# Optimization experiments

Hardware: AMD Instinct MI355X
Metric: run time of the kernel (lower is better)

The kernel has to match this reference:

```python
import math
import jax, jax.numpy as jnp
from jax import lax
import numpy as np

D_MODEL = 2048
BATCH = 2
SEQ = 4096
DEPTH = 1
DEC_BATCH = 128
DEC_SEQ = 4
PAST_LEN = 16384

N_META = 16
WINDOW = 128
BLOCK = 128
A_HEADS = 16
A_KV_HEADS = 4
A_GROUP = A_HEADS // A_KV_HEADS
A_HEAD_DIM = 64
A_ROT_DIM = A_HEAD_DIM // 4
A_ROPE_THETA = 500000.0
A_WIDTH = A_HEADS * A_HEAD_DIM
A_KV_WIDTH = A_KV_HEADS * A_HEAD_DIM
R_HEADS = 8
R_KEY_DIM = 128
R_VAL_DIM = 256
R_QK_WIDTH = R_HEADS * R_KEY_DIM
R_V_WIDTH = R_HEADS * R_VAL_DIM
R_ROPE_THETA = 10000.0
R_CHUNK = 128
EPS = 1e-6
GN_EPS = 1e-5
NEG_INF = -1e30
SPLITS = (A_WIDTH, A_KV_WIDTH, A_KV_WIDTH, A_WIDTH, R_QK_WIDTH, R_QK_WIDTH, R_V_WIDTH, R_V_WIDTH, D_MODEL, D_MODEL)
SPLIT_POINTS = tuple(int(s) for s in np.cumsum(SPLITS)[:-1])
IN_WIDTH = sum(SPLITS)


def rms_norm(x, g):
    xf = x.astype(jnp.float32)
    y = xf * lax.rsqrt(jnp.mean(xf * xf, axis=-1, keepdims=True) + EPS) * g.astype(jnp.float32)
    return y.astype(x.dtype)


def rope(x, pos, rot_dim, theta):
    half = rot_dim // 2
    inv = jnp.exp(-math.log(theta) * 2.0 * jnp.arange(half, dtype=jnp.float32) / rot_dim)
    ang = pos.astype(jnp.float32)[:, None] * inv[None, :]
    cos = jnp.cos(ang)[:, None, :]
    sin = jnp.sin(ang)[:, None, :]
    xf = x[..., :rot_dim].astype(jnp.float32)
    x1, x2 = xf[..., :half], xf[..., half:]
    rot = jnp.concatenate([x1 * cos - x2 * sin, x2 * cos + x1 * sin], axis=-1).astype(x.dtype)
    return jnp.concatenate([rot, x[..., rot_dim:]], axis=-1)


def layer_inputs(h, pos, norm_g, w_in, q_g, k_g):
    b, t = h.shape[0], h.shape[1]
    u = jnp.einsum('btd,de->bte', rms_norm(h, norm_g), w_in)
    qa, ka, va, za, qr, kr, vr, zr, ga, gr = jnp.split(u, SPLIT_POINTS, axis=-1)
    qa = rope(rms_norm(qa.reshape(b, t, A_HEADS, A_HEAD_DIM), q_g), pos, A_ROT_DIM, A_ROPE_THETA)
    qa = qa.reshape(b, t, A_KV_HEADS, A_GROUP, A_HEAD_DIM)
    ka = rope(rms_norm(ka.reshape(b, t, A_KV_HEADS, A_HEAD_DIM), k_g), pos, A_ROT_DIM, A_ROPE_THETA)
    va = va.reshape(b, t, A_KV_HEADS, A_HEAD_DIM)
    qr = rope(qr.reshape(b, t, R_HEADS, R_KEY_DIM), pos, R_KEY_DIM, R_ROPE_THETA).astype(jnp.float32)
    kr = (rope(kr.reshape(b, t, R_HEADS, R_KEY_DIM), pos, R_KEY_DIM, R_ROPE_THETA).astype(jnp.float32)
          * (R_KEY_DIM ** -0.5))
    vr = vr.reshape(b, t, R_HEADS, R_VAL_DIM).astype(jnp.float32)
    return (qa, ka, va), (qr, kr, vr), (za, zr, ga, gr)


def sink_attend(q, k, v, mask, sink):
    s = jnp.einsum('...qhgd,...khd->...hgqk', q, k).astype(jnp.float32) * (A_HEAD_DIM ** -0.5)
    s = jnp.where(mask, s, NEG_INF)
    sk = sink.astype(jnp.float32)[:, :, None, None]
    m = jnp.maximum(jnp.max(s, axis=-1, keepdims=True), sk)
    p = jnp.exp(s - m)
    p = p / (jnp.sum(p, axis=-1, keepdims=True) + jnp.exp(sk - m))
    o = jnp.einsum('...hgqk,...khd->...qhgd', p.astype(v.dtype), v)
    return o.reshape(o.shape[:-3] + (A_WIDTH,))


def retention_chunk(S, q, k, v, lg):
    S = S.astype(jnp.float32)
    c = q.shape[1]
    idx = jnp.arange(c, dtype=jnp.float32)
    rel = idx[:, None] - idx[None, :]
    decay = jnp.where(rel >= 0, jnp.exp(jnp.maximum(rel, 0.0)[None] * lg[:, None, None]), 0.0)
    inner = jnp.einsum('bihd,bjhd->bhij', q, k) * decay
    o = jnp.einsum('bhij,bjhe->bihe', inner, v)
    o = o + jnp.einsum('bihd,bhde->bihe', q, S) * jnp.exp((idx[:, None] + 1.0) * lg[None, :])[..., None]
    wk = jnp.exp((c - 1.0 - idx)[:, None] * lg[None, :])
    S_new = jnp.exp(c * lg)[:, None, None] * S + jnp.einsum('bjhd,bjhe->bhde', k * wk[..., None], v)
    return o, S_new


def retention_scan(S0, q, k, v, lg):
    b, t, h = q.shape[0], q.shape[1], q.shape[2]
    n = t // R_CHUNK

    def to_chunks(a):
        return a.reshape(b, n, R_CHUNK, h, a.shape[-1]).swapaxes(0, 1)

    def step(S, qkv):
        o, S = retention_chunk(S, qkv[0], qkv[1], qkv[2], lg)
        return S, o

    S, o = lax.scan(step, S0, (to_chunks(q), to_chunks(k), to_chunks(v)))
    return o.swapaxes(0, 1).reshape(b, t, h, R_VAL_DIM), S


def merge_out(o_a, o_r, gates, gn_g, gn_b, w_pa, w_pr, w_o):
    za, zr, ga, gr = gates
    mu = jnp.mean(o_r, axis=-1, keepdims=True)
    var = jnp.mean(jnp.square(o_r - mu), axis=-1, keepdims=True)
    o_r = ((o_r - mu) * lax.rsqrt(var + GN_EPS)).reshape(o_r.shape[:-2] + (R_V_WIDTH,))
    o_r = (o_r * gn_g.astype(jnp.float32) + gn_b.astype(jnp.float32)).astype(zr.dtype)
    y_a = (o_a * jax.nn.silu(za)) @ w_pa
    y_r = (o_r * jax.nn.silu(zr)) @ w_pr
    return (jax.nn.sigmoid(ga) * y_a + jax.nn.sigmoid(gr) * y_r) @ w_o


def setup_inputs(seed: int = 0) -> dict:
    key = jax.random.key(seed)
    ks = jax.random.split(key, 18)
    win_buf = min(WINDOW, PAST_LEN)
    f = jnp.float32
    nrm = jax.random.normal
    return {
        "x_prompt": nrm(ks[0], (BATCH, SEQ, D_MODEL), f),
        "x_sample": nrm(ks[1], (DEC_BATCH, DEC_SEQ, D_MODEL), f),
        "cache_win_k": nrm(ks[2], (DEPTH, DEC_BATCH, win_buf, A_KV_HEADS, A_HEAD_DIM), f),
        "cache_win_v": nrm(ks[3], (DEPTH, DEC_BATCH, win_buf, A_KV_HEADS, A_HEAD_DIM), f),
        "state_ret": 0.5 * nrm(ks[4], (DEPTH, DEC_BATCH, R_HEADS, R_KEY_DIM, R_VAL_DIM), f),
        "meta_tokens": nrm(ks[5], (N_META, D_MODEL), f),
        "norm_gain": 1.0 + 0.02 * nrm(ks[6], (DEPTH, D_MODEL), f),
        "w_in": nrm(ks[7], (DEPTH, D_MODEL, IN_WIDTH), f) * D_MODEL ** -0.5,
        "q_norm_gain": 1.0 + 0.02 * nrm(ks[8], (DEPTH, A_HEAD_DIM), f),
        "k_norm_gain": 1.0 + 0.02 * nrm(ks[9], (DEPTH, A_HEAD_DIM), f),
        "attn_sinks": 0.5 * nrm(ks[10], (DEPTH, A_HEADS), f),
        "ret_gn_gain": 1.0 + 0.02 * nrm(ks[11], (DEPTH, R_V_WIDTH), f),
        "ret_gn_bias": 0.02 * nrm(ks[12], (DEPTH, R_V_WIDTH), f),
        "w_branch_attn": nrm(ks[13], (DEPTH, A_WIDTH, D_MODEL), f) * A_WIDTH ** -0.5,
        "w_branch_ret": nrm(ks[14], (DEPTH, R_V_WIDTH, D_MODEL), f) * R_V_WIDTH ** -0.5,
        "w_out": nrm(ks[15], (DEPTH, D_MODEL, D_MODEL), f) * D_MODEL ** -0.5,
    }


def reference(x_prompt, x_sample, cache_win_k, cache_win_v, state_ret, meta_tokens, norm_gain, w_in,
              q_norm_gain, k_norm_gain, attn_sinks, ret_gn_gain, ret_gn_bias, w_branch_attn,
              w_branch_ret, w_out):
    lg = jnp.asarray(np.log(1.0 - np.exp(np.linspace(np.log(1.0 / 32), np.log(1.0 / 512), R_HEADS)))
                     .astype(np.float32))
    b_p, t_p = x_prompt.shape[0], x_prompt.shape[1]
    b_s, t_s = x_sample.shape[0], x_sample.shape[1]
    win_buf = cache_win_k.shape[2]
    nb = t_p // BLOCK

    pos_m = jnp.arange(N_META)
    pos_p = N_META + jnp.arange(t_p)
    pos_s = PAST_LEN + jnp.arange(t_s)

    mask_m = jnp.tril(jnp.ones((N_META, N_META), bool))
    qi = jnp.arange(BLOCK)[:, None]
    kj = jnp.arange(2 * BLOCK)[None, :] - BLOCK
    band = (kj <= qi) & (kj > qi - WINDOW)
    band = band[None] & ((jnp.arange(nb)[:, None, None] * BLOCK + kj[None]) >= 0)
    mask_p = jnp.concatenate([jnp.ones((nb, BLOCK, N_META), bool), band], axis=-1)[None, :, None, None]
    kpos = jnp.concatenate([PAST_LEN - win_buf + jnp.arange(win_buf), pos_s])
    band_s = ((kpos[None] <= pos_s[:, None]) & (kpos[None] > pos_s[:, None] - WINDOW)
              & (kpos[None] >= N_META))
    mask_s = jnp.concatenate([jnp.ones((t_s, N_META), bool), band_s], axis=-1)

    h_m = meta_tokens[None].astype(x_prompt.dtype)
    h_p = x_prompt
    h_s = x_sample
    wk_p, wv_p, rs_p, wk_s, wv_s, rs_s = [], [], [], [], [], []
    for l in range(DEPTH):
        sink = attn_sinks[l].reshape(A_KV_HEADS, A_GROUP)
        lw = (norm_gain[l], w_in[l], q_norm_gain[l], k_norm_gain[l])
        mw = (ret_gn_gain[l], ret_gn_bias[l], w_branch_attn[l], w_branch_ret[l], w_out[l])

        (qm, km, vm), (rqm, rkm, rvm), gm = layer_inputs(h_m, pos_m, *lw)
        o_am = sink_attend(qm, km, vm, mask_m, sink)
        o_rm, S_m = retention_chunk(jnp.zeros((1, R_HEADS, R_KEY_DIM, R_VAL_DIM), jnp.float32),
                                    rqm, rkm, rvm, lg)
        h_m_next = h_m + merge_out(o_am, o_rm, gm, *mw)

        (qp, kp, vp), (rqp, rkp, rvp), gp = layer_inputs(h_p, pos_p, *lw)
        qb = qp.reshape(b_p, nb, BLOCK, A_KV_HEADS, A_GROUP, A_HEAD_DIM)
        kb = kp.reshape(b_p, nb, BLOCK, A_KV_HEADS, A_HEAD_DIM)
        vb = vp.reshape(b_p, nb, BLOCK, A_KV_HEADS, A_HEAD_DIM)
        shp = (b_p, nb, N_META, A_KV_HEADS, A_HEAD_DIM)
        k_all = jnp.concatenate([jnp.broadcast_to(km[:, None], shp).astype(kb.dtype),
                                 jnp.concatenate([jnp.zeros_like(kb[:, :1]), kb[:, :-1]], axis=1), kb], axis=2)
        v_all = jnp.concatenate([jnp.broadcast_to(vm[:, None], shp).astype(vb.dtype),
                                 jnp.concatenate([jnp.zeros_like(vb[:, :1]), vb[:, :-1]], axis=1), vb], axis=2)
        o_ap = sink_attend(qb, k_all, v_all, mask_p, sink).reshape(b_p, t_p, A_WIDTH)
        S0 = jnp.broadcast_to(S_m, (b_p, R_HEADS, R_KEY_DIM, R_VAL_DIM))
        o_rp, S_p = retention_scan(S0, rqp, rkp, rvp, lg)
        h_p = h_p + merge_out(o_ap, o_rp, gp, *mw)
        wk_p.append(kp[:, -win_buf:])
        wv_p.append(vp[:, -win_buf:])
        rs_p.append(S_p)

        (qs, ks_, vs), (rqs, rks, rvs), gs = layer_inputs(h_s, pos_s, *lw)
        kw = jnp.concatenate([cache_win_k[l].astype(ks_.dtype), ks_], axis=1)
        vw = jnp.concatenate([cache_win_v[l].astype(vs.dtype), vs], axis=1)
        shs = (b_s, N_META, A_KV_HEADS, A_HEAD_DIM)
        k_all_s = jnp.concatenate([jnp.broadcast_to(km[0], shs).astype(kw.dtype), kw], axis=1)
        v_all_s = jnp.concatenate([jnp.broadcast_to(vm[0], shs).astype(vw.dtype), vw], axis=1)
        o_as = sink_attend(qs, k_all_s, v_all_s, mask_s, sink)
        o_rs, S_s = retention_chunk(state_ret[l], rqs, rks, rvs, lg)
        h_s = h_s + merge_out(o_as, o_rs, gs, *mw)
        wk_s.append(kw[:, -win_buf:])
        wv_s.append(vw[:, -win_buf:])
        rs_s.append(S_s)

        h_m = h_m_next

    win_k_prompt = jnp.stack(wk_p)
    win_v_prompt = jnp.stack(wv_p)
    ret_prompt = jnp.stack(rs_p)
    win_k_sample = jnp.stack(wk_s)
    win_v_sample = jnp.stack(wv_s)
    ret_sample = jnp.stack(rs_s)
    return (h_p, h_s, win_k_prompt, win_v_prompt, ret_prompt, win_k_sample, win_v_sample, ret_sample)
```

## Files before the change

### kernel.hip

```cpp
#include <hip/hip_runtime.h>
#include <hip/hip_cooperative_groups.h>
#include <cstdio>
namespace cg = cooperative_groups;

#define LAS __attribute__((address_space(3)))
typedef unsigned short bf16_t;
typedef short bf16x8 __attribute__((ext_vector_type(8)));
typedef short bf16x4 __attribute__((ext_vector_type(4)));
typedef float f32x4 __attribute__((ext_vector_type(4)));
typedef float f32x2 __attribute__((ext_vector_type(2)));
typedef unsigned u32x4 __attribute__((ext_vector_type(4)));
typedef unsigned u32x2 __attribute__((ext_vector_type(2)));

constexpr int DM = 2048, NIN = 12800, MROWS = 8960, MR2 = 8704, TOKP = 8192, ROW_S = 8192, ROW_M = 8704;
constexpr int C_QA = 0, C_KA = 1024, C_VA = 1280, C_ZA = 1536, C_QR = 2560, C_KR = 3584, C_VR = 4608, C_ZR = 6656, C_GA = 8704, C_GR = 10752;
constexpr int UTP = 8960;
constexpr int UT_VA = 0, UT_KR = 256, UT_VR = 1280;
constexpr int TABP = 4128;
constexpr int KCAT = 3072;
constexpr size_t OFF_XN = 0, OFF_WINT = 36700160, OFF_ACAT = 0, OFF_MRG = 53477376;
constexpr size_t OFF_WCAT = 89128960, OFF_WO = OFF_WCAT + 12582912, OFF_U = OFF_WO + 8388608, OFF_UT = OFF_U + 229376000;
constexpr size_t OFF_UCT = OFF_UT + 59637760, OFF_SMT = OFF_UCT + 67108864, OFF_SPT = OFF_SMT + 1048576, OFF_TAB = OFF_SPT + 33554432;
constexpr size_t OFF_COSA = OFF_TAB, OFF_SINA = OFF_COSA + 132096, OFF_COSR = OFF_SINA + 132096, OFF_SINR = OFF_COSR + 1056768;
constexpr size_t OFF_COSRT = OFF_SINR + 1056768, OFF_SINRT = OFF_COSRT + 1056768, WS_END = OFF_SINRT + 1056768;
constexpr size_t O_YP = 0, O_YS = 16777216, O_WKP = 17825792, O_WVP = 17891328, O_RP = 17956864, O_WKS = 18481152, O_WVS = 22675456, O_RS = 26869760;
constexpr int LDS_BYTES = 160 * 1024;

struct Params {
    const float *x_prompt, *x_sample, *cache_k, *cache_v, *state, *meta, *norm_g, *w_in, *q_g, *k_g, *sinks, *gn_g, *gn_b, *w_pa, *w_pr, *w_o;
    float* out; unsigned char* ws; int ph_lo, ph_hi;
};

__device__ __forceinline__ unsigned cvt_pk_bf16(float lo, float hi) { unsigned r; asm("v_cvt_pk_bf16_f32 %0, %1, %2" : "=v"(r) : "v"(lo), "v"(hi)); return r; }
__device__ __forceinline__ bf16_t f2bf(float f) { return (bf16_t)(cvt_pk_bf16(f, 0.f) & 0xffffu); }
__device__ __forceinline__ float bf_lo(unsigned w) { return __uint_as_float(w << 16); }
__device__ __forceinline__ float bf_hi(unsigned w) { return __uint_as_float(w & 0xffff0000u); }
__device__ __forceinline__ float bf2f(bf16_t h) { return __uint_as_float(((unsigned)h) << 16); }
__device__ __forceinline__ float fast_exp(float x) { return __builtin_amdgcn_exp2f(x * 1.4426950408889634f); }
__device__ __forceinline__ float sigmoidf_(float x) { return __builtin_amdgcn_rcpf(1.0f + fast_exp(-x)); }
__device__ __forceinline__ float siluf_(float x) { return x * sigmoidf_(x); }
__device__ __forceinline__ float lg2_of(int h) {
    float r = -0.04580368961312479f;
    r = h == 1 ? -0.030662988889756927f : r; r = h == 2 ? -0.020562769581231145f : r; r = h == 3 ? -0.013805413024509017f : r;
    r = h == 4 ? -0.009275800472620728f : r; r = h == 5 ? -0.006235583073184706f : r; r = h == 6 ? -0.004193268921546044f : r;
    r = h == 7 ? -0.002820519062378663f : r; return r;
}
__device__ __forceinline__ void unpack8(u32x4 w, float* x) { x[0] = bf_lo(w.x); x[1] = bf_hi(w.x); x[2] = bf_lo(w.y); x[3] = bf_hi(w.y); x[4] = bf_lo(w.z); x[5] = bf_hi(w.z); x[6] = bf_lo(w.w); x[7] = bf_hi(w.w); }
__device__ __forceinline__ u32x4 pack8(const float* x) { u32x4 w; w.x = cvt_pk_bf16(x[0], x[1]); w.y = cvt_pk_bf16(x[2], x[3]); w.z = cvt_pk_bf16(x[4], x[5]); w.w = cvt_pk_bf16(x[6], x[7]); return w; }
__device__ __forceinline__ int pidx_of_row(int row) { return row < ROW_S ? 16 + (row & 4095) : (row < ROW_M ? 4112 + ((row - ROW_S) & 3) : row - ROW_M); }

namespace pg8 {
constexpr int BM = 256, BK = 64, HALF = 128, HTB = HALF * BK * 2, STAGE_BYTES = 8 * HTB, NXCD = 8, WGM = 8;
__device__ __forceinline__ int lds_byte(int r, int c) { const int st = (r >> 4) * 2 + (c >> 5), rr = r & 15, cc = c & 31, ob = rr * 64 + cc * 2; return st * 1024 + (ob ^ (((ob >> 9) & 1) << 5)); }
__device__ __forceinline__ void stage_rc(int b, int& R, int& C) { const int st = b / 1024, sb = b % 1024, swz = sb ^ (((sb >> 9) & 1) << 5); R = (st >> 1) * 16 + swz / 64; C = (st & 1) * 32 + (swz % 64) / 2; }
__device__ __forceinline__ int perm32(int rho) { const int n = rho >> 4, i = rho & 15; return 8 * (i >> 2) + 4 * n + (i & 3); }
struct Unit { int pm, pn; };
struct Gemm { const bf16_t* A; const bf16_t* Bt; int M, N, K; };
struct StaticOrder {
    int nM, nN, nwg, G, c;
    __device__ void init(int M, int N, int G_, int c_) { nM = M / BM; nN = N / BM; nwg = nM * nN; G = G_; c = c_; }
    __device__ bool next(int i, Unit& u) const {
        const long L = (long)i * G + c; if (L >= nwg) return false;
        int wgid = (int)L; { const int q = nwg / NXCD, r = nwg % NXCD, xcd = wgid % NXCD, off = wgid / NXCD; wgid = (xcd < r ? xcd * (q + 1) : r * (q + 1) + (xcd - r) * q) + off; }
        const int nig = WGM * nN, gid = wgid / nig, fm = gid * WGM, gsz = (nM - fm) < WGM ? (nM - fm) : WGM;
        u.pm = fm + ((wgid % nig) % gsz); u.pn = (wgid % nig) / gsz; return true;
    }
};

template <class Epi>
__device__ __forceinline__ void gemm_phase(LAS unsigned char* lds, const Gemm g, const StaticOrder& S, const Epi& E) {
    const int tid = threadIdx.x, wid = __builtin_amdgcn_readfirstlane(tid >> 6), lane = tid & 63, wr = wid >> 2, wc = wid & 3, fr = lane & 15, fq = lane >> 4;
    const int K = g.K, nt = K / BK;
    unsigned voffA[2], voffB[2];
#pragma unroll
    for (int i = 0; i < 2; ++i) { int R, C; stage_rc(tid * 16 + i * 8192, R, C); const int Rb = Epi::PERM ? ((R & ~31) + perm32(R & 31)) : R;
        voffA[i] = (unsigned)(R * K + C) * 2u; voffB[i] = (unsigned)(Rb * K + C) * 2u; }
    const size_t kstep = (size_t)(BK * 2);
    const size_t hstep = (size_t)HALF * K * 2;
    const size_t tstep = 2 * hstep;
    const unsigned ldsw = (unsigned)wid * 1024u;
    const int aoff = lds_byte(wr * 64 + fr, fq * 8), boff = lds_byte(wc * 32 + fr, fq * 8);
#define PG8_SA(b, h) (((b) * 2 + (h)) * HTB)
#define PG8_SB(b, h) ((4 + (b) * 2 + (h)) * HTB)
#define PG8_STAGE(bufoff, gbase, voff) do { _Pragma("unroll") for (int _i = 0; _i < 2; ++_i) \
        __builtin_amdgcn_global_load_lds((const unsigned*)((const char*)(gbase) + (voff)[_i]), (LAS unsigned*)(lds + (bufoff) + ldsw + _i * 8192), 16, 0, 0); } while (0)
#define PG8_LDA(dst, b, h) do { _Pragma("unroll") for (int m = 0; m < 4; ++m) _Pragma("unroll") for (int k = 0; k < 2; ++k) dst[m][k] = *(const LAS bf16x8*)(lds + PG8_SA(b, h) + aoff + m * 2048 + k * 1024); } while (0)
#define PG8_LDB(dst, b, h) do { _Pragma("unroll") for (int n = 0; n < 2; ++n) _Pragma("unroll") for (int k = 0; k < 2; ++k) dst[n][k] = *(const LAS bf16x8*)(lds + PG8_SB(b, h) + boff + n * 2048 + k * 1024); } while (0)
#define PG8_MMA(ai, bj, At, Bt) do { __builtin_amdgcn_s_setprio(1); _Pragma("unroll") for (int m = 0; m < 4; ++m) _Pragma("unroll") for (int n = 0; n < 2; ++n) _Pragma("unroll") for (int k = 0; k < 2; ++k) \
        acc[ai][bj][m][n] = __builtin_amdgcn_mfma_f32_16x16x32_bf16(Bt[n][k], At[m][k], acc[ai][bj][m][n], 0, 0, 0); __builtin_amdgcn_s_setprio(0); } while (0)
#define PG8_WAIT_V(n) asm volatile("s_waitcnt vmcnt(" #n ")" ::: "memory")
#define PG8_WAIT_L(n) asm volatile("s_waitcnt lgkmcnt(" #n ")" ::: "memory")
#define PG8_BAR __builtin_amdgcn_s_barrier()
#define PG8_SCHED __builtin_amdgcn_sched_barrier(0)
#define PG8_KBODY do { \
            const bool last = (t == nt - 2); \
            const char* a1 = cA + (size_t)(t + 1) * kstep; \
            const char* a2 = last ? nA : cA + (size_t)(t + 2) * kstep; const char* b2 = last ? nB : cB + (size_t)(t + 2) * kstep; \
            const char* a3 = a2 + kstep; const char* b3 = b2 + kstep; \
            PG8_LDB(B0, 0, 0); PG8_SCHED; PG8_LDA(At, 0, 0); PG8_STAGE(PG8_SA(1, 1), a1 + hstep, voffA); \
            PG8_WAIT_L(8); PG8_BAR; PG8_WAIT_L(0); PG8_MMA(0, 0, At, B0); PG8_BAR; PG8_SCHED; \
            PG8_LDB(B1, 0, 1); PG8_STAGE(PG8_SB(0, 0), b2, voffB); \
            PG8_BAR; PG8_WAIT_L(0); PG8_MMA(0, 1, At, B1); PG8_BAR; \
            PG8_LDA(At, 0, 1); PG8_STAGE(PG8_SA(0, 0), a2, voffA); \
            PG8_BAR; PG8_WAIT_L(0); PG8_MMA(1, 0, At, B0); PG8_BAR; PG8_SCHED; \
            PG8_STAGE(PG8_SB(0, 1), b2 + hstep, voffB); \
            PG8_WAIT_V(6); PG8_BAR; PG8_MMA(1, 1, At, B1); PG8_BAR; \
            PG8_LDB(B0, 1, 0); PG8_SCHED; PG8_LDA(At, 1, 0); PG8_STAGE(PG8_SA(0, 1), a2 + hstep, voffA); \
            PG8_WAIT_L(8); PG8_BAR; PG8_WAIT_L(0); PG8_MMA(0, 0, At, B0); PG8_BAR; PG8_SCHED; \
            PG8_LDB(B1, 1, 1); PG8_STAGE(PG8_SB(1, 0), b3, voffB); \
            PG8_BAR; PG8_WAIT_L(0); PG8_MMA(0, 1, At, B1); PG8_BAR; \
            PG8_LDA(At, 1, 1); PG8_STAGE(PG8_SA(1, 0), a3, voffA); \
            PG8_BAR; PG8_WAIT_L(0); PG8_MMA(1, 0, At, B0); PG8_BAR; PG8_SCHED; \
            PG8_STAGE(PG8_SB(1, 1), b3 + hstep, voffB); \
            PG8_WAIT_V(6); PG8_BAR; PG8_MMA(1, 1, At, B1); PG8_BAR; \
        } while (0)
    Unit cur, nxt; int ui = 0;
    if (!S.next(0, cur)) return;
    f32x4 acc[2][2][4][2];
#pragma unroll
    for (int a = 0; a < 2; ++a)
#pragma unroll
        for (int b = 0; b < 2; ++b)
#pragma unroll
            for (int m = 0; m < 4; ++m)
#pragma unroll
                for (int n = 0; n < 2; ++n) acc[a][b][m][n] = (f32x4){0.f, 0.f, 0.f, 0.f};
    bf16x8 At[4][2], B0[2][2], B1[2][2];
    const char* cA = (const char*)g.A + (size_t)cur.pm * tstep; const char* cB = (const char*)g.Bt + (size_t)cur.pn * tstep;
    PG8_STAGE(PG8_SB(0, 0), cB, voffB); PG8_STAGE(PG8_SA(0, 0), cA, voffA); PG8_STAGE(PG8_SB(0, 1), cB + hstep, voffB); PG8_STAGE(PG8_SA(0, 1), cA + hstep, voffA);
    if (wr == 1) PG8_BAR;
    PG8_WAIT_V(4); PG8_BAR;
    PG8_STAGE(PG8_SB(1, 0), cB + kstep, voffB); PG8_STAGE(PG8_SA(1, 0), cA + kstep, voffA); PG8_STAGE(PG8_SB(1, 1), cB + hstep + kstep, voffB);
    PG8_WAIT_V(6); PG8_BAR;
    for (;;) {
        const bool has_next = S.next(ui + 1, nxt);
        const char* nA = has_next ? (const char*)g.A + (size_t)nxt.pm * tstep : cA; const char* nB = has_next ? (const char*)g.Bt + (size_t)nxt.pn * tstep : cB;
        if constexpr (Epi::MID_T > 0) {
            for (int t = 0; t < Epi::MID_T; t += 2) PG8_KBODY;
            E.mid(acc, cur, wr, wc, fr, fq);
            for (int t = Epi::MID_T; t < nt; t += 2) PG8_KBODY;
        } else {
            for (int t = 0; t < nt; t += 2) PG8_KBODY;
        }
        E(acc, cur, wr, wc, fr, fq);
        if (!has_next) break;
#pragma unroll
        for (int a = 0; a < 2; ++a)
#pragma unroll
            for (int b = 0; b < 2; ++b)
#pragma unroll
                for (int m = 0; m < 4; ++m)
#pragma unroll
                    for (int n = 0; n < 2; ++n) acc[a][b][m][n] = (f32x4){0.f, 0.f, 0.f, 0.f};
        cur = nxt; cA = nA; cB = nB; ++ui;
    }
    PG8_WAIT_V(0);
    if (wr == 0) PG8_BAR;
    PG8_BAR;
#undef PG8_KBODY
#undef PG8_SA
#undef PG8_SB
#undef PG8_STAGE
#undef PG8_LDA
#undef PG8_LDB
#undef PG8_MMA
#undef PG8_WAIT_V
#undef PG8_WAIT_L
#undef PG8_BAR
#undef PG8_SCHED
}
}

struct EpiU {
    static constexpr bool PERM = true; static constexpr int MID_T = 0;
    bf16_t* U; bf16_t* UT;
    __device__ __forceinline__ void operator()(const f32x4 (&acc)[2][2][4][2], const pg8::Unit& u, int wr, int wc, int fr, int fq) const {
        const int row0 = u.pm * 256 + wr * 64 + fr, col0 = u.pn * 256 + wc * 32 + 8 * fq;
#pragma unroll
        for (int ai = 0; ai < 2; ++ai)
#pragma unroll
            for (int m = 0; m < 4; ++m) { bf16_t* rowp = U + (size_t)(row0 + ai * 128 + m * 16) * NIN + col0;
#pragma unroll
                for (int bj = 0; bj < 2; ++bj) { const f32x4 v0 = acc[ai][bj][m][0], v1 = acc[ai][bj][m][1];
                    u32x4 w; w.x = cvt_pk_bf16(v0[0], v0[1]); w.y = cvt_pk_bf16(v0[2], v0[3]); w.z = cvt_pk_bf16(v1[0], v1[1]); w.w = cvt_pk_bf16(v1[2], v1[3]);
                    *(u32x4*)(rowp + bj * 128) = w; } }
        int trow = -1;
        if (u.pn == 5) trow = UT_VA; else if (u.pn >= 14 && u.pn < 18) trow = UT_KR + (u.pn - 14) * 256; else if (u.pn >= 18 && u.pn < 26) trow = UT_VR + (u.pn - 18) * 256;
        if (trow >= 0) {
            bf16_t* base = UT + (size_t)(trow + wc * 32 + 8 * fq) * UTP + row0;
#pragma unroll
            for (int bj = 0; bj < 2; ++bj)
#pragma unroll
                for (int n = 0; n < 2; ++n)
#pragma unroll
                    for (int j = 0; j < 4; ++j) { bf16_t* cp = base + (size_t)(bj * 128 + 4 * n + j) * UTP;
#pragma unroll
                        for (int ai = 0; ai < 2; ++ai)
#pragma unroll
                            for (int m = 0; m < 4; ++m) cp[ai * 128 + m * 16] = f2bf(acc[ai][bj][m][n][j]); }
        }
    }
};
struct EpiMrg {
    static constexpr bool PERM = true; static constexpr int MID_T = 16;
    const bf16_t* U; bf16_t* O;
    __device__ __forceinline__ void mid(f32x4 (&acc)[2][2][4][2], const pg8::Unit& u, int wr, int wc, int fr, int fq) const {
        int row0 = u.pm * 256 + wr * 64 + fr; const int col0 = u.pn * 256 + wc * 32 + 8 * fq;
        asm volatile("" : "+v"(row0));
        const unsigned off0 = ((unsigned)row0 * NIN + col0) * 2u;
        const char* Ub = (const char*)U;
        u32x4 wa[3], wg[3];
#define GOFF(g) (off0 + (unsigned)(((((g) >> 3) * 128 + (((g) >> 1) & 3) * 16) * NIN + ((g) & 1) * 128) * 2))
#pragma unroll
        for (int g = 0; g < 2; ++g) { wa[g] = *(const u32x4*)(Ub + GOFF(g) + C_GA * 2); wg[g] = *(const u32x4*)(Ub + GOFF(g) + C_GR * 2); }
#pragma unroll
        for (int g = 0; g < 16; ++g) {
            if (g + 2 < 16) { wa[(g + 2) % 3] = *(const u32x4*)(Ub + GOFF(g + 2) + C_GA * 2); wg[(g + 2) % 3] = *(const u32x4*)(Ub + GOFF(g + 2) + C_GR * 2); }
            float a[8], r[8]; unpack8(wa[g % 3], a); unpack8(wg[g % 3], r);
#pragma unroll
            for (int e = 0; e < 8; ++e) { const float ratio = (1.0f + fast_exp(-r[e])) * __builtin_amdgcn_rcpf(1.0f + fast_exp(-a[e])); acc[g >> 3][g & 1][(g >> 1) & 3][e >> 2][e & 3] *= ratio; }
            __builtin_amdgcn_sched_barrier(0);
        }
    }
    __device__ __forceinline__ void operator()(const f32x4 (&acc)[2][2][4][2], const pg8::Unit& u, int wr, int wc, int fr, int fq) const {
        int row0 = u.pm * 256 + wr * 64 + fr; const int col0 = u.pn * 256 + wc * 32 + 8 * fq;
        asm volatile("" : "+v"(row0));
        const unsigned off0 = ((unsigned)row0 * NIN + col0) * 2u, ooff0 = ((unsigned)row0 * DM + col0) * 2u;
        const char* Ub = (const char*)U; char* Ob = (char*)O;
        u32x4 wg[16];
#pragma unroll
        for (int g = 0; g < 16; ++g) wg[g] = *(const u32x4*)(Ub + GOFF(g) + C_GR * 2);
#pragma unroll
        for (int g = 0; g < 16; ++g) {
            float r[8], o[8]; unpack8(wg[g], r);
#pragma unroll
            for (int e = 0; e < 8; ++e) o[e] = acc[g >> 3][g & 1][(g >> 1) & 3][e >> 2][e & 3] * sigmoidf_(r[e]);
            *(u32x4*)(Ob + ooff0 + (unsigned)((((g >> 3) * 128 + ((g >> 1) & 3) * 16) * DM + (g & 1) * 128) * 2)) = pack8(o);
        }
#undef GOFF
    }
};
struct EpiOut {
    static constexpr bool PERM = false; static constexpr int MID_T = 0;
    const float* xp; const float* xs; float* yp; float* ys;
    __device__ __forceinline__ void operator()(const f32x4 (&acc)[2][2][4][2], const pg8::Unit& u, int wr, int wc, int fr, int fq) const {
        int row0 = u.pm * 256 + wr * 64 + fr; const int col0 = u.pn * 256 + wc * 32 + 4 * fq;
        asm volatile("" : "+v"(row0));
        const float* xb = u.pm < 32 ? xp : xs - (size_t)TOKP * DM; float* yb = u.pm < 32 ? yp : ys - (size_t)TOKP * DM;
        const unsigned off0 = ((unsigned)row0 * DM + col0) * 4u;
        const char* Xb = (const char*)xb; char* Yb = (char*)yb;
        f32x4 xv[2][4];
#define GOFF(q, k) (off0 + (unsigned)(((((q) >> 2) * 128 + ((q) & 3) * 16) * DM + ((k) >> 1) * 128 + ((k) & 1) * 16) * 4))
#pragma unroll
        for (int k = 0; k < 4; ++k) xv[0][k] = *(const f32x4*)(Xb + GOFF(0, k));
#pragma unroll
        for (int q = 0; q < 8; ++q) {
            if (q + 1 < 8) {
#pragma unroll
                for (int k = 0; k < 4; ++k) xv[(q + 1) & 1][k] = *(const f32x4*)(Xb + GOFF(q + 1, k)); }
#pragma unroll
            for (int k = 0; k < 4; ++k) *(f32x4*)(Yb + GOFF(q, k)) = xv[q & 1][k] + acc[q >> 2][k >> 1][q & 3][k & 1];
            __builtin_amdgcn_sched_barrier(0);
        }
#undef GOFF
    }
};

__device__ __forceinline__ void wtile(const float* W, int N, bf16_t* Wt, int ldt, int koff, int k0, int n0, LAS float* sT, int tid) {
    const int r = tid >> 3, cg = (tid & 7) * 4;
    const float* src = W + (size_t)(k0 + r) * N + n0 + cg;
    f32x4 v[8];
#pragma unroll
    for (int q = 0; q < 8; ++q) v[q] = __builtin_nontemporal_load((const f32x4*)(src + q * 32));
#pragma unroll
    for (int q = 0; q < 8; ++q) { LAS float* d = sT + r * 257 + cg + q * 32; d[0] = v[q][0]; d[1] = v[q][1]; d[2] = v[q][2]; d[3] = v[q][3]; }
    __syncthreads();
    const int nn = tid >> 2, k8 = (tid & 3) * 8;
#pragma unroll
    for (int q = 0; q < 4; ++q) { const int n = nn + q * 128; float o[8];
#pragma unroll
        for (int i = 0; i < 8; ++i) o[i] = sT[(k8 + (q & 1) * 32 + i) * 257 + nn + (q >> 1) * 128];
        (void)n;
        *(u32x4*)(Wt + (size_t)(n0 + nn + (q >> 1) * 128) * ldt + koff + k0 + k8 + (q & 1) * 32) = pack8(o); }
    __syncthreads();
}
__device__ void phase0(const Params& p, LAS unsigned char* lds) {
    const int tid = threadIdx.x, lane = tid & 63, wid = tid >> 6, bid = blockIdx.x, nb = gridDim.x;
    unsigned char* ws = p.ws;
    { float* cosA = (float*)(ws + OFF_COSA); float* sinA = (float*)(ws + OFF_SINA);
      for (int e = bid * 512 + tid; e < 4116 * 8; e += nb * 512) { const int pidx = e >> 3, i = e & 7; const double pos = pidx < 4112 ? (double)pidx : (double)(16384 + pidx - 4112);
          const double inv = exp(-13.122363377404328 * (2.0 * i / 16.0)); double rev = pos * inv * 0.15915494309189535; rev -= rint(rev);
          cosA[e] = __builtin_amdgcn_cosf((float)rev); sinA[e] = __builtin_amdgcn_sinf((float)rev); }
      float* cosR = (float*)(ws + OFF_COSR); float* sinR = (float*)(ws + OFF_SINR); float* cosRT = (float*)(ws + OFF_COSRT); float* sinRT = (float*)(ws + OFF_SINRT);
      for (int e = bid * 512 + tid; e < 4116 * 64; e += nb * 512) { const int pidx = e >> 6, i = e & 63; const double pos = pidx < 4112 ? (double)pidx : (double)(16384 + pidx - 4112);
          const double inv = exp(-9.210340371976182 * (2.0 * i / 128.0)); double rev = pos * inv * 0.15915494309189535; rev -= rint(rev);
          const float c = __builtin_amdgcn_cosf((float)rev), s = __builtin_amdgcn_sinf((float)rev);
          cosR[e] = c; sinR[e] = s; cosRT[i * TABP + pidx] = c; sinRT[i * TABP + pidx] = s; } }
// ... 335 lines not shown
#pragma unroll
    for (int o = 1; o < 64; o <<= 1) s += __shfl_xor(s, o);
    if (lane == 0) sred[wid] = s;
    __syncthreads();
    const float mean = (sred[2 * i] + sred[2 * i + 1]) * (1.0f / 256.0f);
    const float d0 = o0 - mean, d1 = o1 - mean;
    float q = d0 * d0 + d1 * d1;
#pragma unroll
    for (int o = 1; o < 64; o <<= 1) q += __shfl_xor(q, o);
    if (lane == 0) sred[8 + wid] = q;
    __syncthreads();
    const float var = (sred[8 + 2 * i] + sred[8 + 2 * i + 1]) * (1.0f / 256.0f);
    const float rstd = rsqrtf(var + 1e-5f);
    const size_t row = (size_t)(ROW_S + bs * 4 + i); const int cc = h * 256 + dv2;
    const unsigned zw = *(const unsigned*)(U + row * NIN + C_ZR + cc);
    const float y0 = (d0 * rstd * p.gn_g[cc] + p.gn_b[cc]) * siluf_(bf_lo(zw)), y1 = (d1 * rstd * p.gn_g[cc + 1] + p.gn_b[cc + 1]) * siluf_(bf_hi(zw));
    *(unsigned*)(Acat + row * KCAT + 1024 + cc) = cvt_pk_bf16(y0, y1);
    __syncthreads();
}

__device__ void phase3_scan(const Params& p) {
    const int gt = blockIdx.x * 512 + threadIdx.x;
    if (gt >= 131072) return;
    const int b = gt >> 16, h = (gt >> 13) & 7, rem = gt & 8191;
    const float* UcT = (const float*)(p.ws + OFF_UCT); const float* SmT = (const float*)(p.ws + OFF_SMT); bf16_t* SpT = (bf16_t*)(p.ws + OFF_SPT);
    const float g128 = __builtin_amdgcn_exp2f(128.0f * lg2_of(h));
    f32x4 S = *(const f32x4*)(SmT + (size_t)h * 32768 + rem * 4);
    const size_t off0 = ((size_t)(b * 32 * 8 + h)) * 32768 + rem * 4;
    f32x4 ua[8], ub[8];
#pragma unroll
    for (int k = 0; k < 8; ++k) ua[k] = *(const f32x4*)(UcT + off0 + (size_t)k * 262144);
#pragma unroll
    for (int k = 0; k < 8; ++k) ub[k] = *(const f32x4*)(UcT + off0 + (size_t)(8 + k) * 262144);
#pragma unroll
    for (int k = 0; k < 8; ++k) { u32x2 w; w.x = cvt_pk_bf16(S[0], S[1]); w.y = cvt_pk_bf16(S[2], S[3]); *(u32x2*)(SpT + off0 + (size_t)k * 262144) = w; S = g128 * S + ua[k]; }
#pragma unroll
    for (int k = 0; k < 8; ++k) ua[k] = *(const f32x4*)(UcT + off0 + (size_t)(16 + k) * 262144);
#pragma unroll
    for (int k = 0; k < 8; ++k) { u32x2 w; w.x = cvt_pk_bf16(S[0], S[1]); w.y = cvt_pk_bf16(S[2], S[3]); *(u32x2*)(SpT + off0 + (size_t)(8 + k) * 262144) = w; S = g128 * S + ub[k]; }
#pragma unroll
    for (int k = 0; k < 8; ++k) ub[k] = *(const f32x4*)(UcT + off0 + (size_t)(24 + k) * 262144);
#pragma unroll
    for (int k = 0; k < 8; ++k) { u32x2 w; w.x = cvt_pk_bf16(S[0], S[1]); w.y = cvt_pk_bf16(S[2], S[3]); *(u32x2*)(SpT + off0 + (size_t)(16 + k) * 262144) = w; S = g128 * S + ua[k]; }
#pragma unroll
    for (int k = 0; k < 8; ++k) { u32x2 w; w.x = cvt_pk_bf16(S[0], S[1]); w.y = cvt_pk_bf16(S[2], S[3]); *(u32x2*)(SpT + off0 + (size_t)(24 + k) * 262144) = w; S = g128 * S + ub[k]; }
    const int dv = rem >> 5, dk = (rem & 31) * 4;
    float* o = p.out + O_RP + ((size_t)(b * 8 + h) * 128 + dk) * 256 + dv;
    o[0] = S[0]; o[256] = S[1]; o[512] = S[2]; o[768] = S[3];
}

__device__ void ret_out_item(const Params& p, LAS unsigned char* lds, int item) {
    int tid_ = threadIdx.x; asm volatile("" : "+v"(tid_)); const int tid = tid_, lane = tid & 63, wid = __builtin_amdgcn_readfirstlane(tid >> 6), fr = lane & 15, fq = lane >> 4;
    const int h = item & 7, c = (item >> 3) & 31, b = item >> 8;
    const bf16_t* U = (const bf16_t*)(p.ws + OFF_U); const bf16_t* UT = (const bf16_t*)(p.ws + OFF_UT); bf16_t* Acat = (bf16_t*)(p.ws + OFF_ACAT);
    const bf16_t* SpT = (const bf16_t*)(p.ws + OFF_SPT) + (size_t)item * 32768;
    const float* cosR = (const float*)(p.ws + OFF_COSR); const float* sinR = (const float*)(p.ws + OFF_SINR);
    constexpr int TP = 136;
    LAS bf16_t* sK = (LAS bf16_t*)lds; LAS bf16_t* sX = sK + 128 * TP; LAS float* sGN = (LAS float*)(sX + 256 * TP);
    const int tokrow0 = b * 4096 + c * 128, pidx0 = 16 + c * 128;
    sGN[tid] = tid < 256 ? p.gn_g[h * 256 + tid] : p.gn_b[h * 256 + tid - 256];
    const float lg2 = lg2_of(h);
    bf16x8 qf[4];
    { const int i = wid * 16 + fr; const bf16_t* src = U + (size_t)(tokrow0 + i) * NIN + C_QR + h * 128 + fq * 8;
      float x[4][8];
#pragma unroll
      for (int ks = 0; ks < 4; ++ks) { const u32x4 w = *(const u32x4*)(src + ks * 32); unpack8(w, x[ks]); }
#pragma unroll
      for (int ks = 0; ks < 2; ++ks) { const float* cp = cosR + (size_t)(pidx0 + i) * 64 + ks * 32 + fq * 8; const float* sp = sinR + (size_t)(pidx0 + i) * 64 + ks * 32 + fq * 8;
          const f32x4 c0 = *(const f32x4*)cp, c1 = *(const f32x4*)(cp + 4), s0 = *(const f32x4*)sp, s1 = *(const f32x4*)(sp + 4);
#pragma unroll
          for (int e = 0; e < 8; ++e) { const float cs = e < 4 ? c0[e & 3] : c1[e & 3], sn = e < 4 ? s0[e & 3] : s1[e & 3]; const float x1 = x[ks][e], x2 = x[ks + 2][e];
              x[ks][e] = x1 * cs - x2 * sn; x[ks + 2][e] = x2 * cs + x1 * sn; } }
#pragma unroll
      for (int ks = 0; ks < 4; ++ks) qf[ks] = __builtin_bit_cast(bf16x8, pack8(x[ks])); }
#pragma unroll
    for (int q = 0; q < 2; ++q) { const int t = tid + q * 512; const int j = t >> 3, ch = t & 7;
        const bf16_t* src = U + (size_t)(tokrow0 + j) * NIN + C_KR + h * 128 + ch * 8;
        const u32x4 wa = *(const u32x4*)src, wb = *(const u32x4*)(src + 64);
        float a[8], bb[8], o1[8], o2[8]; unpack8(wa, a); unpack8(wb, bb);
        const float* cp = cosR + (size_t)(pidx0 + j) * 64 + ch * 8; const float* sp = sinR + (size_t)(pidx0 + j) * 64 + ch * 8;
        const f32x4 c0 = *(const f32x4*)cp, c1 = *(const f32x4*)(cp + 4), s0 = *(const f32x4*)sp, s1 = *(const f32x4*)(sp + 4);
#pragma unroll
        for (int e = 0; e < 8; ++e) { const float cs = e < 4 ? c0[e & 3] : c1[e & 3], sn = e < 4 ? s0[e & 3] : s1[e & 3];
            o1[e] = (a[e] * cs - bb[e] * sn) * 0.08838834764831845f; o2[e] = (bb[e] * cs + a[e] * sn) * 0.08838834764831845f; }
        *(LAS u32x4*)(sK + j * TP + ch * 8) = pack8(o1); *(LAS u32x4*)(sK + j * TP + 64 + ch * 8) = pack8(o2); }
    { u32x4 tmp[8];
#pragma unroll
      for (int q = 0; q < 8; ++q) { const int t = tid + q * 512; const int dv = t >> 4, ch = t & 15; tmp[q] = *(const u32x4*)(UT + (size_t)(UT_VR + h * 256 + dv) * UTP + tokrow0 + ch * 8); }
#pragma unroll
      for (int q = 0; q < 8; ++q) { const int t = tid + q * 512; const int dv = t >> 4, ch = t & 15; *(LAS u32x4*)(sX + dv * TP + ch * 8) = tmp[q]; } }
    __syncthreads();
    const int iq = wid * 16 + fr;
    bf16x8 pf[4];
#pragma unroll
    for (int k2 = 0; k2 < 4; ++k2) {
        u32x4 pw = (u32x4){0u, 0u, 0u, 0u};
        if (2 * k2 <= wid) {
            f32x4 s0 = (f32x4){0.f, 0.f, 0.f, 0.f}, s1 = (f32x4){0.f, 0.f, 0.f, 0.f};
#pragma unroll
            for (int ks = 0; ks < 4; ++ks) { const bf16x8 k0 = *(const LAS bf16x8*)(sK + (k2 * 32 + fr) * TP + ks * 32 + fq * 8), k1 = *(const LAS bf16x8*)(sK + (k2 * 32 + 16 + fr) * TP + ks * 32 + fq * 8);
                s0 = __builtin_amdgcn_mfma_f32_16x16x32_bf16(k0, qf[ks], s0, 0, 0, 0); s1 = __builtin_amdgcn_mfma_f32_16x16x32_bf16(k1, qf[ks], s1, 0, 0, 0); }
            float v[8];
#pragma unroll
            for (int r = 0; r < 4; ++r) { const int j0 = k2 * 32 + fq * 4 + r, j1 = j0 + 16;
                v[r] = j0 <= iq ? s0[r] * __builtin_amdgcn_exp2f(-(float)(j0 + 1) * lg2) : 0.f; v[4 + r] = j1 <= iq ? s1[r] * __builtin_amdgcn_exp2f(-(float)(j1 + 1) * lg2) : 0.f; }
            pw = pack8(v);
        }
        pf[k2] = __builtin_bit_cast(bf16x8, pw);
    }
    f32x4 o[16];
#pragma unroll
    for (int dt = 0; dt < 16; ++dt) { o[dt] = (f32x4){0.f, 0.f, 0.f, 0.f};
#pragma unroll
        for (int k2 = 0; k2 < 4; ++k2) if (2 * k2 <= wid) { const LAS bf16_t* vr = sX + (dt * 16 + fr) * TP + k2 * 32 + fq * 4;
            const u32x2 lo = *(const LAS u32x2*)vr, hi = *(const LAS u32x2*)(vr + 16); const u32x4 vw = (u32x4){lo.x, lo.y, hi.x, hi.y};
            o[dt] = __builtin_amdgcn_mfma_f32_16x16x32_bf16(__builtin_bit_cast(bf16x8, vw), pf[k2], o[dt], 0, 0, 0); } }
    { u32x4 tmp[8];
#pragma unroll
      for (int q = 0; q < 8; ++q) tmp[q] = *(const u32x4*)(SpT + (size_t)(tid + q * 512) * 8);
      __syncthreads();
#pragma unroll
      for (int q = 0; q < 8; ++q) { const int t = tid + q * 512; const int dv = t >> 4, ch = t & 15; *(LAS u32x4*)(sX + dv * TP + ch * 8) = tmp[q]; } }
    __syncthreads();
    const size_t row = (size_t)(tokrow0 + iq);
    u32x2 zr[16];
#pragma unroll
    for (int dt = 0; dt < 16; ++dt) zr[dt] = *(const u32x2*)(U + row * NIN + C_ZR + h * 256 + dt * 16 + fq * 4);
#pragma unroll
    for (int dt = 0; dt < 16; ++dt)
#pragma unroll
        for (int ks = 0; ks < 4; ++ks) { const bf16x8 sf = *(const LAS bf16x8*)(sX + (dt * 16 + fr) * TP + ks * 32 + fq * 8); o[dt] = __builtin_amdgcn_mfma_f32_16x16x32_bf16(sf, qf[ks], o[dt], 0, 0, 0); }
    const float gi1 = __builtin_amdgcn_exp2f((float)(iq + 1) * lg2);
    float sum = 0.f;
#pragma unroll
    for (int dt = 0; dt < 16; ++dt) { o[dt] *= gi1; sum += (o[dt][0] + o[dt][1]) + (o[dt][2] + o[dt][3]); }
    sum += __shfl_xor(sum, 16); sum += __shfl_xor(sum, 32);
    const float mean = sum * (1.0f / 256.0f);
    float q = 0.f;
#pragma unroll
    for (int dt = 0; dt < 16; ++dt) { o[dt] -= mean; q += (o[dt][0] * o[dt][0] + o[dt][1] * o[dt][1]) + (o[dt][2] * o[dt][2] + o[dt][3] * o[dt][3]); }
    q += __shfl_xor(q, 16); q += __shfl_xor(q, 32);
    const float rstd = rsqrtf(q * (1.0f / 256.0f) + 1e-5f);
#pragma unroll
    for (int dt = 0; dt < 16; ++dt) { const int cc = h * 256 + dt * 16 + fq * 4;
        const f32x4 gg = *(const LAS f32x4*)(sGN + dt * 16 + fq * 4), gb = *(const LAS f32x4*)(sGN + 256 + dt * 16 + fq * 4);
        const u32x2 zw = zr[dt];
        const float y0 = (o[dt][0] * rstd * gg[0] + gb[0]) * siluf_(bf_lo(zw.x)), y1 = (o[dt][1] * rstd * gg[1] + gb[1]) * siluf_(bf_hi(zw.x));
        const float y2 = (o[dt][2] * rstd * gg[2] + gb[2]) * siluf_(bf_lo(zw.y)), y3 = (o[dt][3] * rstd * gg[3] + gb[3]) * siluf_(bf_hi(zw.y));
        u32x2 w; w.x = cvt_pk_bf16(y0, y1); w.y = cvt_pk_bf16(y2, y3);
        *(u32x2*)(Acat + row * KCAT + 1024 + cc) = w; }
    __syncthreads();
}

__global__ void __launch_bounds__(512, 2) mega(Params p) {
    extern __shared__ __attribute__((aligned(16))) unsigned char shm[];
    LAS unsigned char* lds = (LAS unsigned char*)shm;
    cg::grid_group grid = cg::this_grid();
    const int bid = blockIdx.x, nb = gridDim.x;
    unsigned char* ws = p.ws;
#ifndef REP
#define REP 0
#endif
#define PH(n) ((n) >= p.ph_lo && (n) < p.ph_hi)
#define SEAM(n) do { if ((n) + 1 > p.ph_lo && (n) + 1 < p.ph_hi) grid.sync(); } while (0)
#define REPS(n) for (int rep_ = 0; rep_ <= ((REP >> (n)) & 1); ++rep_)
#define RSYNC do { if (rep_) grid.sync(); } while (0)
    if (PH(0)) REPS(0) { RSYNC; phase0(p, lds); }
    SEAM(0);
    if (PH(1)) REPS(1) { RSYNC; pg8::Gemm g{(const bf16_t*)(ws + OFF_XN), (const bf16_t*)(ws + OFF_WINT), MROWS, NIN, DM}; pg8::StaticOrder S; S.init(g.M, g.N, nb, bid);
        EpiU E{(bf16_t*)(ws + OFF_U), (bf16_t*)(ws + OFF_UT)}; pg8::gemm_phase<EpiU>(lds, g, S, E); }
    SEAM(1);
    if (PH(2)) REPS(2) { RSYNC;
        const int n_my = (2312 - bid + nb - 1) / nb;
        for (int k = 0; k < n_my; ++k) { const int it = bid + nb * ((bid & 1) ? n_my - 1 - k : k);
            if (it < 256) attn_prompt_item(p, lds, it);
            else if (it < 776) ret_chunk_item(p, lds, it - 256);
            else if (it < 1288) attn_sample_item(p, lds, it - 776);
            else ret_sample_item(p, lds, it - 1288);
        }
    }
    SEAM(2);
    if (PH(3)) REPS(3) { RSYNC; phase3_scan(p); }
    SEAM(3);
    if (PH(4)) REPS(4) { RSYNC; for (int it = bid; it < 512; it += nb) ret_out_item(p, lds, it); }
    SEAM(4);
    if (PH(5)) REPS(5) { RSYNC; pg8::Gemm g{(const bf16_t*)(ws + OFF_ACAT), (const bf16_t*)(ws + OFF_WCAT), MR2, DM, KCAT}; pg8::StaticOrder S; S.init(g.M, g.N, nb, bid);
        EpiMrg E{(const bf16_t*)(ws + OFF_U), (bf16_t*)(ws + OFF_MRG)}; pg8::gemm_phase<EpiMrg>(lds, g, S, E); }
    SEAM(5);
    if (PH(6)) REPS(6) { RSYNC; pg8::Gemm g{(const bf16_t*)(ws + OFF_MRG), (const bf16_t*)(ws + OFF_WO), MR2, DM, DM}; pg8::StaticOrder S; S.init(g.M, g.N, nb, bid);
        EpiOut E{p.x_prompt, p.x_sample, p.out + O_YP, p.out + O_YS}; pg8::gemm_phase<EpiOut>(lds, g, S, E); }
#undef REPS
#undef RSYNC
#undef PH
#undef SEAM
}

extern "C" void kernel_launch(void* const* d_in, const int* in_sizes, int n_in, void* d_out, int out_size, void* d_ws, size_t ws_size, hipStream_t stream) {
    static int grid = 0;
    if (grid == 0) {
        if (n_in != 16 || ws_size < WS_END) { fprintf(stderr, "kernel_launch: unexpected n_in %d / ws %zu (need %zu)\n", n_in, ws_size, (size_t)WS_END); grid = -1; return; }
        int dev = 0, cus = 0, per_cu = 0;
        hipGetDevice(&dev); hipDeviceGetAttribute(&cus, hipDeviceAttributeMultiprocessorCount, dev);
        if (hipFuncSetAttribute((const void*)mega, hipFuncAttributeMaxDynamicSharedMemorySize, LDS_BYTES) != hipSuccess) { fprintf(stderr, "kernel_launch: hipFuncSetAttribute failed\n"); grid = -1; return; }
        if (hipOccupancyMaxActiveBlocksPerMultiprocessor(&per_cu, (const void*)mega, 512, LDS_BYTES) != hipSuccess || per_cu < 1) { fprintf(stderr, "kernel_launch: occupancy query says %d\n", per_cu); per_cu = 1; (void)hipGetLastError(); }
        grid = cus;
    }
    if (grid < 0) return;
    Params p{};
    p.x_prompt = (const float*)d_in[0]; p.x_sample = (const float*)d_in[1]; p.cache_k = (const float*)d_in[2]; p.cache_v = (const float*)d_in[3]; p.state = (const float*)d_in[4];
    p.meta = (const float*)d_in[5]; p.norm_g = (const float*)d_in[6]; p.w_in = (const float*)d_in[7]; p.q_g = (const float*)d_in[8]; p.k_g = (const float*)d_in[9]; p.sinks = (const float*)d_in[10];
    p.gn_g = (const float*)d_in[11]; p.gn_b = (const float*)d_in[12]; p.w_pa = (const float*)d_in[13]; p.w_pr = (const float*)d_in[14]; p.w_o = (const float*)d_in[15];
    p.out = (float*)d_out; p.ws = (unsigned char*)d_ws; p.ph_lo = 0; p.ph_hi = 7;
    void* args[] = {&p};
    hipError_t e = hipLaunchCooperativeKernel((const void*)mega, dim3(grid), dim3(512), args, LDS_BYTES, stream);
    if (e != hipSuccess) fprintf(stderr, "cooperative launch failed: %s (grid %d)\n", hipGetErrorString(e), grid);
}
```

Before: 1.100 ms.

## Replace cooperative grid.sync with hierarchical per-XCD atomic barrier

Swaps the cooperative-groups grid barrier between phases for a custom two-level barrier. Blocks first count arrivals per XCD (read from the hardware XCC id register), and one leader per XCD then joins a top-level counter, with a spin timeout as a safety valve. The goal is to cut the latency of global barriers across the six phase seams. It adds a memset of the barrier words before each launch and relies on relaxed atomics plus fences, which risks correctness or hangs if the arrival counts are wrong. It also adds REP-gated debug hooks that repeat an epilogue or the barrier for timing.

```diff
diff --git a/kernel.hip b/kernel.hip
--- a/kernel.hip
+++ b/kernel.hip
@@ -2,6 +2,9 @@
 #include <hip/hip_cooperative_groups.h>
 #include <cstdio>
 namespace cg = cooperative_groups;
+#ifndef REP
+#define REP 0
+#endif
 
 #define LAS __attribute__((address_space(3)))
 typedef unsigned short bf16_t;
@@ -24,6 +27,7 @@
 constexpr size_t OFF_COSA = OFF_TAB, OFF_SINA = OFF_COSA + 132096, OFF_COSR = OFF_SINA + 132096, OFF_SINR = OFF_COSR + 1056768;
 constexpr size_t OFF_COSRT = OFF_SINR + 1056768, OFF_SINRT = OFF_COSRT + 1056768, WS_END = OFF_SINRT + 1056768;
 constexpr size_t O_YP = 0, O_YS = 16777216, O_WKP = 17825792, O_WVP = 17891328, O_RP = 17956864, O_WKS = 18481152, O_WVS = 22675456, O_RS = 26869760;
+constexpr size_t OFF_BAR = (WS_END + 255) & ~(size_t)255, WS_END2 = OFF_BAR + 3456 * 4;
 constexpr int LDS_BYTES = 160 * 1024;
 
 struct Params {
@@ -143,6 +147,7 @@
             for (int t = 0; t < nt; t += 2) PG8_KBODY;
         }
         E(acc, cur, wr, wc, fr, fq);
+        if constexpr ((REP & 128) != 0 && Epi::MID_T == 0 && Epi::PERM) E(acc, cur, wr, wc, fr, fq);
         if (!has_next) break;
 #pragma unroll
         for (int a = 0; a < 2; ++a)
@@ -784,19 +789,83 @@
     __syncthreads();
 }
 
+
+#define XB_TMO      128
+#define XB_XCNT(j)  (256  + 64 * (j))
+#define XB_XSUB(j)  (1280 + 64 * (j))
+#define XB_XGEN(j)  (2304 + 64 * (j))
+#define XB_TOP      3328
+#define XB_TOPGEN   3392
+#define XCD_BAR_WORDS 3456
+#define XB_SPIN_CAP (1u << 18)
+__device__ __forceinline__ unsigned xb_ld(unsigned* p)              { return __hip_atomic_load(p, __ATOMIC_RELAXED, __HIP_MEMORY_SCOPE_AGENT); }
+__device__ __forceinline__ unsigned xb_add(unsigned* p, unsigned v) { return __hip_atomic_fetch_add(p, v, __ATOMIC_RELAXED, __HIP_MEMORY_SCOPE_AGENT); }
+__device__ __forceinline__ unsigned xb_xcc_id() { return (unsigned)__builtin_amdgcn_s_getreg((3 << 11) | 20) & 0xFu; }
+#define XB_SPIN(cond, bar) do { unsigned _sp = 0; while (cond) { __builtin_amdgcn_s_sleep(1); \
+    if ((++_sp & 255u) == 0u) { if (xb_ld(&(bar)[XB_TMO])) break; if (_sp > XB_SPIN_CAP) { atomicAdd(&(bar)[XB_TMO], 1u); break; } } } } while (0)
+struct XcdBarrier { unsigned* bar; unsigned x; volatile LAS unsigned* st; };
+__device__ __forceinline__ XcdBarrier xcd_barrier_post(unsigned* bar, volatile LAS unsigned* st) {
+    XcdBarrier b; b.bar = bar; b.x = xb_xcc_id(); b.st = st;
+    if (threadIdx.x == 0) (void)xb_add(&bar[XB_XCNT(b.x)], 1u);
+    return b;
+}
+__device__ __forceinline__ void xcd_barrier_complete(unsigned* bar, unsigned x, unsigned& nloc, unsigned& nx) {
+    const unsigned G = gridDim.x * gridDim.y * gridDim.z;
+    unsigned sum, cnt, mine, sp = 0u;
+    for (;;) {
+        sum = 0u; cnt = 0u; mine = 0u;
+#pragma unroll
+        for (unsigned j = 0; j < 16; ++j) { const unsigned c = xb_ld(&bar[XB_XCNT(j)]); sum += c; cnt += (c > 0u) ? 1u : 0u; mine = (j == x) ? c : mine; }
+        if (sum == G) break;
+        __builtin_amdgcn_s_sleep(1);
+        if ((++sp & 255u) == 0u) { if (xb_ld(&bar[XB_TMO])) break; if (sp > XB_SPIN_CAP) { atomicAdd(&bar[XB_TMO], 1u); break; } }
+    }
+    nloc = mine > 0u ? mine : 1u; nx = cnt > 0u ? cnt : 1u;
+}
+__device__ __forceinline__ void xcd_barrier(const XcdBarrier& b) {
+    asm volatile("s_waitcnt vmcnt(0)" ::: "memory");
+    __syncthreads();
+    if (threadIdx.x == 0) {
+        unsigned* bar = b.bar;
+        __builtin_amdgcn_s_waitcnt(0);
+        unsigned nloc = b.st[0], nx = b.st[1];
+        if (nloc == 0u) { xcd_barrier_complete(bar, b.x, nloc, nx); b.st[0] = nloc; b.st[1] = nx; }
+        const unsigned old = xb_add(&bar[XB_XSUB(b.x)], 1u);
+        const unsigned gen = old / nloc;
+        if (old + 1u == (gen + 1u) * nloc) {
+            __builtin_amdgcn_fence(__ATOMIC_RELEASE, "agent");
+            asm volatile("s_waitcnt vmcnt(0)" ::: "memory");
+            const unsigned og = xb_add(&bar[XB_TOP], 1u);
+            const unsigned tg = og / nx;
+            if (og + 1u == (tg + 1u) * nx) xb_add(&bar[XB_TOPGEN], 1u);
+            else XB_SPIN(xb_ld(&bar[XB_TOPGEN]) == tg, bar);
+            __builtin_amdgcn_fence(__ATOMIC_ACQUIRE, "agent");
+            xb_add(&bar[XB_XGEN(b.x)], 1u);
+            asm volatile("s_waitcnt vmcnt(0)" ::: "memory");
+        } else {
+            XB_SPIN(xb_ld(&bar[XB_XGEN(b.x)]) == gen, bar);
+            __builtin_amdgcn_fence(__ATOMIC_ACQUIRE, "agent");
+            asm volatile("s_waitcnt vmcnt(0)" ::: "memory");
+        }
+    }
+    __syncthreads();
+}
+
 __global__ void __launch_bounds__(512, 2) mega(Params p) {
     extern __shared__ __attribute__((aligned(16))) unsigned char shm[];
     LAS unsigned char* lds = (LAS unsigned char*)shm;
     cg::grid_group grid = cg::this_grid();
     const int bid = blockIdx.x, nb = gridDim.x;
     unsigned char* ws = p.ws;
-#ifndef REP
-#define REP 0
-#endif
+    volatile LAS unsigned* xst = (volatile LAS unsigned*)(lds + LDS_BYTES - 16);
+    if (threadIdx.x == 0) { xst[0] = 0u; xst[1] = 0u; }
+    __syncthreads();
+    const XcdBarrier xb = xcd_barrier_post((unsigned*)(ws + OFF_BAR), xst);
+    if (p.ph_hi > 1000) grid.sync();
 #define PH(n) ((n) >= p.ph_lo && (n) < p.ph_hi)
-#define SEAM(n) do { if ((n) + 1 > p.ph_lo && (n) + 1 < p.ph_hi) grid.sync(); } while (0)
+#define SEAM(n) do { if ((n) + 1 > p.ph_lo && (n) + 1 < p.ph_hi) xcd_barrier(xb); } while (0)
 #define REPS(n) for (int rep_ = 0; rep_ <= ((REP >> (n)) & 1); ++rep_)
-#define RSYNC do { if (rep_) grid.sync(); } while (0)
+#define RSYNC do { if (rep_) xcd_barrier(xb); } while (0)
     if (PH(0)) REPS(0) { RSYNC; phase0(p, lds); }
     SEAM(0);
     if (PH(1)) REPS(1) { RSYNC; pg8::Gemm g{(const bf16_t*)(ws + OFF_XN), (const bf16_t*)(ws + OFF_WINT), MROWS, NIN, DM}; pg8::StaticOrder S; S.init(g.M, g.N, nb, bid);
@@ -821,6 +890,7 @@
     SEAM(5);
     if (PH(6)) REPS(6) { RSYNC; pg8::Gemm g{(const bf16_t*)(ws + OFF_MRG), (const bf16_t*)(ws + OFF_WO), MR2, DM, DM}; pg8::StaticOrder S; S.init(g.M, g.N, nb, bid);
         EpiOut E{p.x_prompt, p.x_sample, p.out + O_YP, p.out + O_YS}; pg8::gemm_phase<EpiOut>(lds, g, S, E); }
+    if (REP & 256) { for (int i = 0; i < 10; ++i) xcd_barrier(xb); }
 #undef REPS
 #undef RSYNC
 #undef PH
@@ -830,7 +900,7 @@
 extern "C" void kernel_launch(void* const* d_in, const int* in_sizes, int n_in, void* d_out, int out_size, void* d_ws, size_t ws_size, hipStream_t stream) {
     static int grid = 0;
     if (grid == 0) {
-        if (n_in != 16 || ws_size < WS_END) { fprintf(stderr, "kernel_launch: unexpected n_in %d / ws %zu (need %zu)\n", n_in, ws_size, (size_t)WS_END); grid = -1; return; }
+        if (n_in != 16 || ws_size < WS_END2) { fprintf(stderr, "kernel_launch: unexpected n_in %d / ws %zu (need %zu)\n", n_in, ws_size, (size_t)WS_END2); grid = -1; return; }
         int dev = 0, cus = 0, per_cu = 0;
         hipGetDevice(&dev); hipDeviceGetAttribute(&cus, hipDeviceAttributeMultiprocessorCount, dev);
         if (hipFuncSetAttribute((const void*)mega, hipFuncAttributeMaxDynamicSharedMemorySize, LDS_BYTES) != hipSuccess) { fprintf(stderr, "kernel_launch: hipFuncSetAttribute failed\n"); grid = -1; return; }
@@ -843,6 +913,7 @@
     p.meta = (const float*)d_in[5]; p.norm_g = (const float*)d_in[6]; p.w_in = (const float*)d_in[7]; p.q_g = (const float*)d_in[8]; p.k_g = (const float*)d_in[9]; p.sinks = (const float*)d_in[10];
     p.gn_g = (const float*)d_in[11]; p.gn_b = (const float*)d_in[12]; p.w_pa = (const float*)d_in[13]; p.w_pr = (const float*)d_in[14]; p.w_o = (const float*)d_in[15];
     p.out = (float*)d_out; p.ws = (unsigned char*)d_ws; p.ph_lo = 0; p.ph_hi = 7;
+    if (hipMemsetAsync((unsigned char*)d_ws + OFF_BAR, 0, 3456 * 4, stream) != hipSuccess) { fprintf(stderr, "kernel_launch: memset of barrier words failed\n"); return; }
     void* args[] = {&p};
     hipError_t e = hipLaunchCooperativeKernel((const void*)mega, dim3(grid), dim3(512), args, LDS_BYTES, stream);
     if (e != hipSuccess) fprintf(stderr, "cooperative launch failed: %s (grid %d)\n", hipGetErrorString(e), grid);
```

New measurement: 963.8 us. 1.14x faster.
